# Optimization experiments

Hardware: AMD Instinct MI355X
Metric: run time of the kernel (lower is better)

## Reference

```python
"""One inference step (1 layer) of a hybrid decoder with parallel head groups (Hymba-style).

Each layer:  h = RMSNorm(x);  z = h @ W_in  (one combined projection, columns split into
  [attention q | k | v | conformer GLU value | GLU gate]);
  group B: sliding-window GQA (window 128) with QK-RMSNorm, rotary (theta 1e4, full head dim)
           and learned per-head attention sinks, banded 128-blocks for the prompt;
  group A: Conformer conv module: GLU -> causal depthwise conv (width 31) -> LayerNorm over
           channels -> swish;
  x = x + concat(attn_out, conv_out) @ W_out   (one output projection; it also serves as the
           Conformer's final pointwise projection);
  x = x + relu(RMSNorm(x) @ W_up)^2 @ W_down   (squared-ReLU MLP, hidden 4*D_MODEL).

Inputs: x_prompt (BATCH, SEQ, D_MODEL), x_sample (DEC_BATCH, DEC_SEQ, D_MODEL),
  cache_k / cache_v (DEPTH, DEC_BATCH, WIN_BUF, N_KV_HEADS, HEAD_DIM)  (last WIN_BUF rotated, normed keys / values,
     row j = position PAST_LEN - WIN_BUF + j),
  state_conv (DEPTH, DEC_BATCH, CONV_WIDTH-1, CONV_CH)  (last 30 GLU-output rows), then the weights.
Output tuple:
  y_prompt (BATCH, SEQ, D_MODEL), y_sample (DEC_BATCH, DEC_SEQ, D_MODEL),
  new_k_prompt, new_v_prompt (DEPTH, BATCH, min(WINDOW, SEQ), N_KV_HEADS, HEAD_DIM),
  new_conv_prompt (DEPTH, BATCH, CONV_WIDTH-1, CONV_CH),
  new_k_sample, new_v_sample (DEPTH, DEC_BATCH, WIN_BUF, N_KV_HEADS, HEAD_DIM),
  new_conv_sample (DEPTH, DEC_BATCH, CONV_WIDTH-1, CONV_CH).
"""
import jax, jax.numpy as jnp
from jax import lax

D_MODEL = 2048
BATCH = 4
SEQ = 2048
DEPTH = 1
DEC_BATCH = 32
DEC_SEQ = 1
PAST_LEN = 16384

MIX_WIDTH = D_MODEL
ATTN_WIDTH = MIX_WIDTH // 2
CONV_CH = MIX_WIDTH - ATTN_WIDTH
HEAD_DIM = 64
N_HEADS = ATTN_WIDTH // HEAD_DIM
N_KV_HEADS = 4
GROUP = N_HEADS // N_KV_HEADS
KV_DIM = N_KV_HEADS * HEAD_DIM
WINDOW = 128
CONV_WIDTH = 31
D_FF = 4 * D_MODEL
ROPE_THETA = 10000.0
EPS = 1e-6
IN_COLS = ATTN_WIDTH + 2 * KV_DIM + 2 * CONV_CH
NEG = -1e30


def rms_norm(x, g):
    xf = x.astype(jnp.float32)
    y = xf * lax.rsqrt(jnp.mean(xf * xf, axis=-1, keepdims=True) + EPS)
    return (y * g.astype(jnp.float32)).astype(x.dtype)


def layer_norm(x, g, b):
    xf = x.astype(jnp.float32)
    mu = jnp.mean(xf, axis=-1, keepdims=True)
    xc = xf - mu
    y = xc * lax.rsqrt(jnp.mean(xc * xc, axis=-1, keepdims=True) + EPS)
    return (y * g.astype(jnp.float32) + b.astype(jnp.float32)).astype(x.dtype)


def rope(x, pos):
    half = HEAD_DIM // 2
    inv = ROPE_THETA ** (-jnp.arange(half, dtype=jnp.float32) / half)
    ang = pos.astype(jnp.float32)[:, None] * inv[None, :]
    cos = jnp.cos(ang)[:, None, :]
    sin = jnp.sin(ang)[:, None, :]
    xf = x.astype(jnp.float32)
    x1, x2 = xf[..., :half], xf[..., half:]
    return jnp.concatenate([x1 * cos - x2 * sin, x2 * cos + x1 * sin], axis=-1).astype(x.dtype)


def softmax_with_sink(s, sinks, mask):
    sink = sinks.astype(jnp.float32).reshape(N_KV_HEADS, GROUP, 1, 1)
    s = jnp.where(mask, s, NEG)
    m = jnp.maximum(jnp.max(s, axis=-1, keepdims=True), sink)
    p = jnp.exp(s - m)
    return p / (jnp.sum(p, axis=-1, keepdims=True) + jnp.exp(sink - m))


def attn_prompt(q, k, v, sinks):
    B, S = q.shape[0], q.shape[1]
    NB = S // WINDOW
    qb = q.reshape(B, NB, WINDOW, N_KV_HEADS, GROUP, HEAD_DIM)
    kb = k.reshape(B, NB, WINDOW, N_KV_HEADS, HEAD_DIM)
    vb = v.reshape(B, NB, WINDOW, N_KV_HEADS, HEAD_DIM)
    pad = ((0, 0), (1, 0), (0, 0), (0, 0), (0, 0))
    kk = jnp.concatenate([jnp.pad(kb, pad)[:, :-1], kb], axis=2)
    vv = jnp.concatenate([jnp.pad(vb, pad)[:, :-1], vb], axis=2)
    s = jnp.einsum('bnqkgd,bnskd->bnkgqs', qb, kk,
                   preferred_element_type=jnp.float32) * (HEAD_DIM ** -0.5)
    qi = jnp.arange(WINDOW)[:, None] + WINDOW
    kj = jnp.arange(2 * WINDOW)[None, :]
    diff = qi - kj
    band = (diff >= 0) & (diff < WINDOW)
    blk = jnp.arange(NB)[:, None, None]
    valid = (blk > 0) | (kj[None] >= WINDOW)
    mask = (band[None] & valid)[None, :, None, None]
    p = softmax_with_sink(s, sinks, mask)
    o = jnp.einsum('bnkgqs,bnskd->bnqkgd', p.astype(v.dtype), vv)
    return o.reshape(B, S, N_HEADS * HEAD_DIM)


def attn_sample(q, k, v, k_buf, v_buf, sinks):
    B, DS = q.shape[0], q.shape[1]
    WB = k_buf.shape[1]
    kk = jnp.concatenate([k_buf, k], axis=1)
    vv = jnp.concatenate([v_buf, v], axis=1)
    qg = q.reshape(B, DS, N_KV_HEADS, GROUP, HEAD_DIM)
    s = jnp.einsum('bqkgd,bskd->bkgqs', qg, kk,
                   preferred_element_type=jnp.float32) * (HEAD_DIM ** -0.5)
    q_pos = PAST_LEN + jnp.arange(DS)
    k_pos = PAST_LEN - WB + jnp.arange(WB + DS)
    diff = q_pos[:, None] - k_pos[None, :]
    mask = (diff >= 0) & (diff < WINDOW)
    p = softmax_with_sink(s, sinks, mask)
    o = jnp.einsum('bkgqs,bskd->bqkgd', p.astype(v.dtype), vv)
    return o.reshape(B, DS, N_HEADS * HEAD_DIM), kk[:, -WB:], vv[:, -WB:]


def causal_dwconv(u, buf, w, b):
    full = jnp.concatenate([buf, u], axis=1)
    y = lax.conv_general_dilated(full, w[:, None, :], window_strides=(1,), padding='VALID',
                                 dimension_numbers=('NWC', 'WIO', 'NWC'),
                                 feature_group_count=CONV_CH)
    return y + b, full[:, -(CONV_WIDTH - 1):]


def layer(x, pos, k_buf, v_buf, c_buf, norm_mix_g, w_in, q_norm_g, k_norm_g, sinks,
          conv_w, conv_b, conv_ln_g, conv_ln_b, w_out, norm_mlp_g, w_up, w_down, is_prompt):
    B, S = x.shape[0], x.shape[1]
    h = rms_norm(x, norm_mix_g)
    z = h @ w_in
    q = z[..., :ATTN_WIDTH].reshape(B, S, N_HEADS, HEAD_DIM)
    k = z[..., ATTN_WIDTH:ATTN_WIDTH + KV_DIM].reshape(B, S, N_KV_HEADS, HEAD_DIM)
    v = z[..., ATTN_WIDTH + KV_DIM:ATTN_WIDTH + 2 * KV_DIM].reshape(B, S, N_KV_HEADS, HEAD_DIM)
    u_val = z[..., ATTN_WIDTH + 2 * KV_DIM:ATTN_WIDTH + 2 * KV_DIM + CONV_CH]
    u_gate = z[..., ATTN_WIDTH + 2 * KV_DIM + CONV_CH:]
    q = rope(rms_norm(q, q_norm_g), pos)
    k = rope(rms_norm(k, k_norm_g), pos)
    if is_prompt:
        a = attn_prompt(q, k, v, sinks)
        wb = min(WINDOW, S)
        new_k, new_v = k[:, -wb:], v[:, -wb:]
    else:
        a, new_k, new_v = attn_sample(q, k, v, k_buf, v_buf, sinks)
    u = u_val * jax.nn.sigmoid(u_gate)
    c, new_c = causal_dwconv(u, c_buf, conv_w, conv_b)
    c = jax.nn.silu(layer_norm(c, conv_ln_g, conv_ln_b))
    x = x + jnp.concatenate([a, c], axis=-1) @ w_out
    hm = rms_norm(x, norm_mlp_g)
    x = x + jnp.square(jax.nn.relu(hm @ w_up)) @ w_down
    return x, new_k, new_v, new_c


def setup_inputs(seed: int = 0) -> dict:
    key = jax.random.key(seed)
    ks = jax.random.split(key, 20)
    f32 = jnp.float32
    wb = min(WINDOW, PAST_LEN)
    nrm = lambda k, shp, s: jax.random.normal(k, shp, f32) * s
    return {
        "x_prompt": nrm(ks[0], (BATCH, SEQ, D_MODEL), 1.0),
        "x_sample": nrm(ks[1], (DEC_BATCH, DEC_SEQ, D_MODEL), 1.0),
        "cache_k": nrm(ks[2], (DEPTH, DEC_BATCH, wb, N_KV_HEADS, HEAD_DIM), 1.0),
        "cache_v": nrm(ks[3], (DEPTH, DEC_BATCH, wb, N_KV_HEADS, HEAD_DIM), 1.0),
        "state_conv": nrm(ks[4], (DEPTH, DEC_BATCH, CONV_WIDTH - 1, CONV_CH), 0.5),
        "norm_mix_g": 1.0 + nrm(ks[5], (DEPTH, D_MODEL), 0.02),
        "w_in": nrm(ks[6], (DEPTH, D_MODEL, IN_COLS), D_MODEL ** -0.5),
        "q_norm_g": 1.0 + nrm(ks[7], (DEPTH, HEAD_DIM), 0.02),
        "k_norm_g": 1.0 + nrm(ks[8], (DEPTH, HEAD_DIM), 0.02),
        "sinks": nrm(ks[9], (DEPTH, N_HEADS), 0.5),
        "conv_w": nrm(ks[10], (DEPTH, CONV_WIDTH, CONV_CH), CONV_WIDTH ** -0.5),
        "conv_b": nrm(ks[11], (DEPTH, CONV_CH), 0.02),
        "conv_ln_g": 1.0 + nrm(ks[12], (DEPTH, CONV_CH), 0.02),
        "conv_ln_b": nrm(ks[13], (DEPTH, CONV_CH), 0.02),
        "w_out": nrm(ks[14], (DEPTH, MIX_WIDTH, D_MODEL), MIX_WIDTH ** -0.5),
        "norm_mlp_g": 1.0 + nrm(ks[15], (DEPTH, D_MODEL), 0.02),
        "w_up": nrm(ks[16], (DEPTH, D_MODEL, D_FF), D_MODEL ** -0.5),
        "w_down": nrm(ks[17], (DEPTH, D_FF, D_MODEL), D_FF ** -0.5),
    }


def reference(x_prompt, x_sample, cache_k, cache_v, state_conv, norm_mix_g, w_in, q_norm_g,
              k_norm_g, sinks, conv_w, conv_b, conv_ln_g, conv_ln_b, w_out, norm_mlp_g,
              w_up, w_down):
    pos_p = jnp.arange(x_prompt.shape[1])
    pos_s = PAST_LEN + jnp.arange(x_sample.shape[1])
    zero_conv = jnp.zeros((x_prompt.shape[0], CONV_WIDTH - 1, CONV_CH), x_prompt.dtype)
    xp, xs = x_prompt, x_sample
    kp, vp, cp, ksm, vsm, csm = [], [], [], [], [], []
    for l in range(DEPTH):
        w = (norm_mix_g[l], w_in[l], q_norm_g[l], k_norm_g[l], sinks[l], conv_w[l], conv_b[l],
             conv_ln_g[l], conv_ln_b[l], w_out[l], norm_mlp_g[l], w_up[l], w_down[l])
        xp, nk, nv, nc = layer(xp, pos_p, None, None, zero_conv, *w, is_prompt=True)
        kp.append(nk); vp.append(nv); cp.append(nc)
        xs, nk, nv, nc = layer(xs, pos_s, cache_k[l], cache_v[l], state_conv[l], *w,
                               is_prompt=False)
        ksm.append(nk); vsm.append(nv); csm.append(nc)
    new_k_prompt = jnp.stack(kp)
    new_v_prompt = jnp.stack(vp)
    new_conv_prompt = jnp.stack(cp)
    new_k_sample = jnp.stack(ksm)
    new_v_sample = jnp.stack(vsm)
    new_conv_sample = jnp.stack(csm)
    return (xp, xs, new_k_prompt, new_v_prompt, new_conv_prompt, new_k_sample, new_v_sample, new_conv_sample)
```

## Files before the change

kernel.hip:

```cpp
#include <hip/hip_runtime.h>
#include <hip/hip_cooperative_groups.h>
#include <cstdio>
#include <cstdint>
namespace cg = cooperative_groups;
#define MK_N_LAUNCHES 1
namespace pg8 {
#define PG8_LAS __attribute__((address_space(3)))
typedef unsigned short bf16_t;
typedef short bf16x8 __attribute__((ext_vector_type(8)));
typedef float f32x4 __attribute__((ext_vector_type(4)));
typedef unsigned u32x4 __attribute__((ext_vector_type(4)));
constexpr int BM = 256, BK = 64, HALF = 128, HTB = HALF * BK * 2  , STAGE_BYTES = 8 * HTB, NXCD = 8, WGM = 8;

__host__ __device__ __forceinline__ int lds_byte(int r, int c) { const int st = (r >> 4) * 2 + (c >> 5), rr = r & 15, cc = c & 31, ob = rr * 64 + cc * 2; return st * 1024 + (ob ^ (((ob >> 9) & 1) << 5)); }
__host__ __device__ __forceinline__ void stage_rc(int b, int& R, int& C) { const int st = b / 1024, sb = b % 1024, swz = sb ^ (((sb >> 9) & 1) << 5); R = (st >> 1) * 16 + swz / 64; C = (st & 1) * 32 + (swz % 64) / 2; }
__host__ __device__ __forceinline__ int perm32(int rho) { const int n = rho >> 4, i = rho & 15; return 8 * (i >> 2) + 4 * n + (i & 3); }

struct Unit { int pm, pn; };
struct Gemm { const bf16_t* A; const bf16_t* Bt; int M, N, K; };

struct StaticOrder {
    int nM, nN, nwg, G, c;
    __host__ __device__ void init(int M, int N, int G_, int c_) { nM = M / BM; nN = N / BM; nwg = nM * nN; G = G_; c = c_; }
    __host__ __device__ bool next(int i, Unit& u) const {
// ... 303 lines not shown
                        v4u w; w.x = pk2(v0[0], v0[1]); w.y = pk2(v0[2], v0[3]); w.z = pk2(v1[0], v1[1]); w.w = pk2(v1[2], v1[3]);
                        *(v4u*)(V + (size_t)r * 256 + 64 * wc + 32 * bj + 8 * fq) = w;
                        if (s >= SEQ - 128) {
                            float* o = out + O_VP + ((size_t)(b * 128 + s - (SEQ - 128)) * 4 + wc) * 64 + 32 * bj + 8 * fq;
                            *(f32x4*)o = v0; *(f32x4*)(o + 4) = v1;
                        }
                    }
                }
        } else {
            const int ch = 128 * (pn - 6) + 32 * wc + 8 * fq;
#pragma unroll
            for (int ai = 0; ai < 2; ++ai)
#pragma unroll
                for (int m = 0; m < 4; ++m) {
                    const int r = rbase + ai * 128 + m * 16, s = r & (SEQ - 1), b = r >> 11;
                    const f32x4 a0 = acc[ai][0][m][0], a1 = acc[ai][0][m][1], g0 = acc[ai][1][m][0], g1 = acc[ai][1][m][1];
                    f32x4 u0, u1;
#pragma unroll
                    for (int j = 0; j < 4; ++j) { u0[j] = a0[j] * sigmoidf_(g0[j]); u1[j] = a1[j] * sigmoidf_(g1[j]); }
                    v4u w; w.x = pk2(u0[0], u0[1]); w.y = pk2(u0[2], u0[3]); w.z = pk2(u1[0], u1[1]); w.w = pk2(u1[2], u1[3]);
                    *(v4u*)(U + (size_t)r * 1024 + ch) = w;
                    if (s >= SEQ - 30) {
                        float* o = out + O_CP + (size_t)(b * 30 + s - (SEQ - 30)) * 1024 + ch;
                        *(f32x4*)o = u0; *(f32x4*)(o + 4) = u1;
                    }
                }
        }
    }
};
struct Epi3 {
    static constexpr bool PERM = true, AFTER_DRAIN = false;
    const float* xp; float* Y; bf16* X1G; const float* gm; float* SSQ;
    __device__ __forceinline__ void operator()(const f32x4 (&acc)[2][2][4][2], const Unit& u, int wr, int wc, int fr, int fq) const {
        const int rbase = u.pm * 256 + wr * 64 + fr, col0 = u.pn * 256 + wc * 32 + 8 * fq;
        f32x4 gv[2][2];
#pragma unroll
        for (int bj = 0; bj < 2; ++bj)
#pragma unroll
            for (int n = 0; n < 2; ++n) gv[bj][n] = *(const f32x4*)(gm + col0 + bj * 128 + 4 * n);
#pragma unroll
        for (int ai = 0; ai < 2; ++ai)
#pragma unroll
            for (int m = 0; m < 4; ++m) {
                const int r = rbase + ai * 128 + m * 16; float ss = 0.f;
#pragma unroll
                for (int bj = 0; bj < 2; ++bj) {
                    const size_t off = (size_t)r * DM + col0 + bj * 128;
                    const f32x4 v0 = acc[ai][bj][m][0] + *(const f32x4*)(xp + off), v1 = acc[ai][bj][m][1] + *(const f32x4*)(xp + off + 4);
                    *(f32x4*)(Y + off) = v0; *(f32x4*)(Y + off + 4) = v1;
                    ss += dot4(v0, v0) + dot4(v1, v1);
                    const f32x4 h0 = v0 * gv[bj][0], h1 = v1 * gv[bj][1];
                    v4u w; w.x = pk2(h0[0], h0[1]); w.y = pk2(h0[2], h0[3]); w.z = pk2(h1[0], h1[1]); w.w = pk2(h1[2], h1[3]);
                    *(v4u*)(X1G + off) = w;
                }
                ss += __shfl_xor(ss, 16); ss += __shfl_xor(ss, 32);
                if (fq == 0) atomicAdd(SSQ + r, ss);
            }
    }
};
struct Epi4 {
    static constexpr bool PERM = true, AFTER_DRAIN = false;
    float* SSQ; bf16* H;
    __device__ __forceinline__ void operator()(const f32x4 (&acc)[2][2][4][2], const Unit& u, int wr, int wc, int fr, int fq) const {
        const int rbase = u.pm * 256 + wr * 64 + fr, col0 = u.pn * 256 + wc * 32 + 8 * fq;
#pragma unroll
        for (int ai = 0; ai < 2; ++ai)
#pragma unroll
            for (int m = 0; m < 4; ++m) {
                const int r = rbase + ai * 128 + m * 16;
                const float rstd = rsqrtf(__hip_atomic_load(SSQ + r, __ATOMIC_RELAXED, __HIP_MEMORY_SCOPE_AGENT) * (1.0f / DM) + EPS);
#pragma unroll
                for (int bj = 0; bj < 2; ++bj) {
                    f32x4 v0 = acc[ai][bj][m][0] * rstd, v1 = acc[ai][bj][m][1] * rstd;
#pragma unroll
                    for (int j = 0; j < 4; ++j) { v0[j] = fmaxf(v0[j], 0.f); v0[j] *= v0[j]; v1[j] = fmaxf(v1[j], 0.f); v1[j] *= v1[j]; }
                    v4u w; w.x = pk2(v0[0], v0[1]); w.y = pk2(v0[2], v0[3]); w.z = pk2(v1[0], v1[1]); w.w = pk2(v1[2], v1[3]);
                    *(v4u*)(H + (size_t)r * FF + col0 + bj * 128) = w;
                }
            }
    }
};
struct Epi5 {
    static constexpr bool PERM = true, AFTER_DRAIN = false;
    float* Y;
    __device__ __forceinline__ void operator()(const f32x4 (&acc)[2][2][4][2], const Unit& u, int wr, int wc, int fr, int fq) const {
        const int rbase = u.pm * 256 + wr * 64 + fr, col0 = u.pn * 256 + wc * 32 + 8 * fq;
#pragma unroll
        for (int ai = 0; ai < 2; ++ai)
#pragma unroll
            for (int m = 0; m < 4; ++m) {
                const int r = rbase + ai * 128 + m * 16;
#pragma unroll
                for (int bj = 0; bj < 2; ++bj) {
                    float* p = Y + (size_t)r * DM + col0 + bj * 128;
                    const f32x4 v0 = acc[ai][bj][m][0] + *(const f32x4*)p, v1 = acc[ai][bj][m][1] + *(const f32x4*)(p + 4);
                    *(f32x4*)p = v0; *(f32x4*)(p + 4) = v1;
                }
            }
    }
};

template <class EpiS>
__device__ __forceinline__ void skinny_phase(LAS unsigned char* lds, const bf16* As, const bf16* Bt, int N, int K, int start, int stride, const EpiS& E) {
    const int tid = threadIdx.x, wave = __builtin_amdgcn_readfirstlane(tid >> 6), lane = tid & 63, fr = lane & 15, fq = lane >> 4;
    LAS float* red = (LAS float*)lds;
    const int kw = K >> 3, kb = wave * kw;
    for (int unit = start; unit < (N >> 4); unit += stride) {
        f32x4 a0 = {0.f, 0.f, 0.f, 0.f}, a1 = {0.f, 0.f, 0.f, 0.f};
        const bf16* bp = Bt + (size_t)(16 * unit + fr) * K + kb + 8 * fq;
        const bf16* ap0 = As + (size_t)fr * K + kb + 8 * fq;
        const bf16* ap1 = ap0 + (size_t)16 * K;
#pragma unroll 4
        for (int k = 0; k < kw; k += 32) {
            const bf16x8 b = *(const bf16x8*)(bp + k), x0 = *(const bf16x8*)(ap0 + k), x1 = *(const bf16x8*)(ap1 + k);
            a0 = __builtin_amdgcn_mfma_f32_16x16x32_bf16(b, x0, a0, 0, 0, 0);
            a1 = __builtin_amdgcn_mfma_f32_16x16x32_bf16(b, x1, a1, 0, 0, 0);
        }
        *(LAS f32x4*)(red + (wave * 2 + 0) * 256 + lane * 4) = a0;
        *(LAS f32x4*)(red + (wave * 2 + 1) * 256 + lane * 4) = a1;
        __syncthreads();
        const int row = tid >> 4, cj = tid & 15, idx = (row >> 4) * 256 + ((row & 15) + 16 * (cj >> 2)) * 4 + (cj & 3);
        float s = 0.f;
#pragma unroll
        for (int w = 0; w < 8; ++w) s += red[w * 512 + idx];
        E(row, 16 * unit + cj, s);
        __syncthreads();
    }
}
struct EpiS1 { float* ZS; __device__ __forceinline__ void operator()(int row, int col, float v) const { ZS[row * INC + win_logical_col(col)] = v; } };
struct EpiS3 { const float* xs; float* Y; bf16* X1G; const float* gm; float* SSQ;
    __device__ __forceinline__ void operator()(int row, int col, float v) const {
        const float x1 = xs[row * DM + col] + v; Y[(size_t)(MP + row) * DM + col] = x1; X1G[(size_t)(MP + row) * DM + col] = (bf16)f2bf(x1 * gm[col]);
        float ss = x1 * x1; ss += __shfl_xor(ss, 1); ss += __shfl_xor(ss, 2); ss += __shfl_xor(ss, 4); ss += __shfl_xor(ss, 8);
        if ((threadIdx.x & 15) == 0) atomicAdd(SSQ + MP + row, ss);
    } };
struct EpiS4 { float* SSQ; bf16* H;
    __device__ __forceinline__ void operator()(int row, int col, float v) const {
        const float rstd = rsqrtf(__hip_atomic_load(SSQ + MP + row, __ATOMIC_RELAXED, __HIP_MEMORY_SCOPE_AGENT) * (1.0f / DM) + EPS);
        float h = fmaxf(v * rstd, 0.f); h *= h; H[(size_t)(MP + row) * FF + col] = (bf16)f2bf(h);
    } };
struct EpiS5 { float* Y; __device__ __forceinline__ void operator()(int row, int col, float v) const { float* p = Y + (size_t)(MP + row) * DM + col; *p = *p + v; } };

__device__ __forceinline__ void p0_transpose_item(const float* W, int K, int N, bf16* WT, int k0, int n0, int drow0, LAS float* scr, int lane) {
#pragma unroll 8
    for (int i = 0; i < 32; ++i) { const int kk = 2 * i + (lane >> 5); scr[kk * 33 + (lane & 31)] = W[(size_t)(k0 + kk) * N + n0 + (lane & 31)]; }
    LDS_WAIT(); asm volatile("" ::: "memory");
    const int c = lane & 7;
#pragma unroll
    for (int j = 0; j < 4; ++j) { const int n = (lane >> 3) + 8 * j; const LAS float* s = scr + (8 * c) * 33 + n;
        v4u o; o.x = pk2(s[0 * 33], s[1 * 33]); o.y = pk2(s[2 * 33], s[3 * 33]); o.z = pk2(s[4 * 33], s[5 * 33]); o.w = pk2(s[6 * 33], s[7 * 33]);
        *(v4u*)(WT + (size_t)(drow0 + n) * K + k0 + 8 * c) = o; }
    LDS_WAIT(); asm volatile("" ::: "memory");
}
__device__ __forceinline__ void rms_row_to_bf16(const float* xrow, const float* g, bf16* orow, int lane) {
    const f32x4* xr = (const f32x4*)xrow + lane; const f32x4* gr = (const f32x4*)g + lane;
    f32x4 v[8]; float s = 0.f;
#pragma unroll
    for (int j = 0; j < 8; ++j) { v[j] = xr[64 * j]; s += dot4(v[j], v[j]); }
    const float rstd = rsqrtf(wave_sum(s) * (1.0f / DM) + EPS);
    v2u* o8 = (v2u*)orow + lane;
#pragma unroll
    for (int j = 0; j < 8; ++j) { const f32x4 y = v[j] * rstd * gr[64 * j]; v2u w; w.x = pk2(y[0], y[1]); w.y = pk2(y[2], y[3]); o8[64 * j] = w; }
}

constexpr int KS_STRIDE = 72, VT_STRIDE = 276, KS_BYTES = 272 * KS_STRIDE * 2, VT_BYTES = 64 * VT_STRIDE * 2;
__device__ __forceinline__ void attn_unit(LAS unsigned char* lds, int b, int nb, int kh, const bf16* Q, const bf16* Kb, const bf16* Vb, bf16* MIX, const float* sinks,
                                          int tid, int wave, int lane) {
    LAS bf16* Ks = (LAS bf16*)lds; LAS bf16* Vt = (LAS bf16*)(lds + KS_BYTES);
    const int fr = lane & 15, fq = lane >> 4;
#pragma unroll
    for (int p = 0; p < 4; ++p) {
        const int idx = p * 512 + tid, key = idx >> 3, c = idx & 7, s = 128 * (nb - 1) + key;
        v4u kv = {0u, 0u, 0u, 0u}, vv = {0u, 0u, 0u, 0u};
        if (s >= 0) { const size_t off = (size_t)(b * SEQ + s) * 256 + 64 * kh + 8 * c; kv = *(const v4u*)(Kb + off); vv = *(const v4u*)(Vb + off); }
        *(LAS v4u*)(Ks + key * KS_STRIDE + 8 * c) = kv;
        LAS bf16* vp = Vt + (8 * c) * VT_STRIDE + key;
        vp[0 * VT_STRIDE] = (bf16)(vv.x & 0xffffu); vp[1 * VT_STRIDE] = (bf16)(vv.x >> 16); vp[2 * VT_STRIDE] = (bf16)(vv.y & 0xffffu); vp[3 * VT_STRIDE] = (bf16)(vv.y >> 16);
        vp[4 * VT_STRIDE] = (bf16)(vv.z & 0xffffu); vp[5 * VT_STRIDE] = (bf16)(vv.z >> 16); vp[6 * VT_STRIDE] = (bf16)(vv.w & 0xffffu); vp[7 * VT_STRIDE] = (bf16)(vv.w >> 16);
    }
    if (tid < 144) *(LAS v4u*)(Ks + 256 * KS_STRIDE + tid * 8) = (v4u){0u, 0u, 0u, 0u};
    for (int i = tid; i < 64 * 20; i += 512) Vt[(i / 20) * VT_STRIDE + 256 + (i % 20)] = 0;
    __syncthreads();
    const int g = wave >> 1, h = 4 * kh + g; const float sink = sinks[h];
#pragma unroll 1
    for (int qi = 0; qi < 4; ++qi) {
        const int qt = 4 * (wave & 1) + qi, i0 = 16 * qt;
        const size_t r = (size_t)b * SEQ + 128 * nb + i0 + fr;
        bf16x8 qf[2];
        qf[0] = *(const bf16x8*)(Q + r * 1024 + 64 * h + 8 * fq); qf[1] = *(const bf16x8*)(Q + r * 1024 + 64 * h + 32 + 8 * fq);
        f32x4 S[10];
#pragma unroll
        for (int t = 0; t < 10; ++t) {
            S[t] = (f32x4){0.f, 0.f, 0.f, 0.f};
#pragma unroll
            for (int ks = 0; ks < 2; ++ks) {
                const bf16x8 kf = *(const LAS bf16x8*)(Ks + (16 * (qt + t) + fr) * KS_STRIDE + 32 * ks + 8 * fq);
                S[t] = __builtin_amdgcn_mfma_f32_16x16x32_bf16(kf, qf[ks], S[t], 0, 0, 0);
            }
        }
        float mx = sink;
#pragma unroll
        for (int t = 0; t < 10; ++t)
#pragma unroll
            for (int j = 0; j < 4; ++j) {
                const int rel = 16 * t + 4 * fq + j - fr;
                const bool ok = rel >= 1 && rel <= 128 && (nb > 0 || (i0 + 16 * t + 4 * fq + j) >= 128);
                S[t][j] = ok ? S[t][j] : -1e30f; mx = fmaxf(mx, S[t][j]);
            }
        mx = fmaxf(mx, __shfl_xor(mx, 16)); mx = fmaxf(mx, __shfl_xor(mx, 32));
        float sum = 0.f;
#pragma unroll
        for (int t = 0; t < 10; ++t)
#pragma unroll
            for (int j = 0; j < 4; ++j) { S[t][j] = __expf(S[t][j] - mx); sum += S[t][j]; }
        sum += __shfl_xor(sum, 16); sum += __shfl_xor(sum, 32); sum += __expf(sink - mx);
        const float inv = 1.0f / sum;
        f32x4 O[4];
#pragma unroll
        for (int dt = 0; dt < 4; ++dt) O[dt] = (f32x4){0.f, 0.f, 0.f, 0.f};
#pragma unroll
        for (int k2 = 0; k2 < 5; ++k2) {
            v4u pw; pw.x = pk2(S[2 * k2][0], S[2 * k2][1]); pw.y = pk2(S[2 * k2][2], S[2 * k2][3]); pw.z = pk2(S[2 * k2 + 1][0], S[2 * k2 + 1][1]); pw.w = pk2(S[2 * k2 + 1][2], S[2 * k2 + 1][3]);
            const bf16x8 pf = __builtin_bit_cast(bf16x8, pw);
#pragma unroll
            for (int dt = 0; dt < 4; ++dt) {
                const LAS bf16* vp = Vt + (16 * dt + fr) * VT_STRIDE + 16 * (qt + 2 * k2) + 4 * fq;
                const v2u lo = *(const LAS v2u*)vp, hi = *(const LAS v2u*)(vp + 16);
                v4u vw; vw.x = lo.x; vw.y = lo.y; vw.z = hi.x; vw.w = hi.y;
                O[dt] = __builtin_amdgcn_mfma_f32_16x16x32_bf16(__builtin_bit_cast(bf16x8, vw), pf, O[dt], 0, 0, 0);
            }
        }
#pragma unroll
        for (int dt = 0; dt < 4; ++dt) {
            v2u w; w.x = pk2(O[dt][0] * inv, O[dt][1] * inv); w.y = pk2(O[dt][2] * inv, O[dt][3] * inv);
            *(v2u*)(MIX + r * DM + 64 * h + 16 * dt + 4 * fq) = w;
        }
    }
    __syncthreads();
}

__device__ __forceinline__ void conv_unit(LAS unsigned char* lds, int b, int tb, const bf16* U, bf16* MIX, const float* cw, const float* cb, const float* lg, const float* lb,
                                          int tid, int wave, int lane) {
    LAS unsigned* tile = (LAS unsigned*)lds;
    LAS float* red = (LAS float*)(lds + 62 * 2048);
    LAS float* fin = red + 512;
    const int s0 = 32 * tb;
    for (int i = tid; i < 62 * 128; i += 512) {
        const int row = i >> 7, c16 = i & 127, s = s0 - 30 + row;
        v4u v = {0u, 0u, 0u, 0u};
        if (s >= 0) v = *(const v4u*)(U + (size_t)(b * SEQ + s) * 1024 + 8 * c16);
        *(LAS v4u*)(tile + row * 512 + 4 * c16) = v;
    }
    f32x2 w[31];
#pragma unroll
    for (int j = 0; j < 31; ++j) w[j] = *(const f32x2*)(cw + j * 1024 + 2 * tid);
    const f32x2 bias = *(const f32x2*)(cb + 2 * tid);
    __syncthreads();
    const f32x2 g = *(const f32x2*)(lg + 2 * tid), be = *(const f32x2*)(lb + 2 * tid);
#pragma unroll 1
    for (int hf = 0; hf < 2; ++hf) {
        f32x2 c[16];
#pragma unroll
        for (int q = 0; q < 2; ++q) {
#pragma unroll
            for (int o = 0; o < 8; ++o) c[8 * q + o] = bias;
#pragma unroll
            for (int rr = 0; rr < 38; ++rr) {
                const unsigned pv = tile[(16 * hf + 8 * q + rr) * 512 + tid];
                const f32x2 v = {bf2f(pv & 0xffffu), bf2f(pv >> 16)};
#pragma unroll
                for (int o = 0; o < 8; ++o) { const int j = rr - o; if (j >= 0 && j <= 30) c[8 * q + o] = c[8 * q + o] + w[j] * v; }
            }
#pragma unroll
            for (int o = 0; o < 8; ++o) {
                const f32x2 x = c[8 * q + o];
                const float s1 = wave_sum(x[0] + x[1]), s2 = wave_sum(x[0] * x[0] + x[1] * x[1]);
                if (lane == 0) { red[(wave * 16 + 8 * q + o) * 2] = s1; red[(wave * 16 + 8 * q + o) * 2 + 1] = s2; }
            }
        }
        __syncthreads();
        if (tid < 32) { float s = 0.f;
#pragma unroll
            for (int wv = 0; wv < 8; ++wv) s += red[wv * 32 + tid];
            fin[tid] = s; }
        __syncthreads();
#pragma unroll
        for (int t = 0; t < 16; ++t) {
            const float mean = fin[2 * t] * (1.0f / CCH), var = fin[2 * t + 1] * (1.0f / CCH) - mean * mean, rstd = rsqrtf(fmaxf(var, 0.f) + EPS);
            const f32x2 y = (c[t] - mean) * rstd * g + be;
            const float o0 = y[0] * sigmoidf_(y[0]), o1 = y[1] * sigmoidf_(y[1]);
            *(unsigned*)(MIX + (size_t)(b * SEQ + s0 + 16 * hf + t) * DM + 1024 + 2 * tid) = pk2(o0, o1);
        }
    }
    __syncthreads();
}

__device__ __forceinline__ void sample_mixer(LAS unsigned char* lds, int b, const float* ZS, const float* cache_k, const float* cache_v, const float* state,
                                             const float* gq, const float* gk, const float* sinks, const float* cw, const float* cb, const float* lg, const float* lb,
                                             const float* cosT, const float* sinT, float* out, bf16* MIX, int tid, int wave, int lane) {
    LAS float* zs = (LAS float*)lds;
    LAS float* qs = zs + 3584;
    LAS float* kn = qs + 1024;
    LAS float* vn = kn + 256;
    LAS float* sc = vn + 256;
    LAS float* rd = sc + 2048;
    for (int i = tid; i < INC; i += 512) zs[i] = ZS[b * INC + i];
    __syncthreads();
    for (int hh = wave; hh < 20; hh += 8) {
        const int base = hh < 16 ? 64 * hh : 1024 + 64 * (hh - 16);
        const float x = zs[base + lane];
        const float rstd = rsqrtf(wave_sum(x * x) * (1.0f / 64.0f) + EPS);
        const float y = x * rstd * (hh < 16 ? gq : gk)[lane];
        const float p = __shfl_xor(y, 32);
        const float co = cosT[2048 * 32 + (lane & 31)], si = sinT[2048 * 32 + (lane & 31)];
        const float o = lane < 32 ? y * co - p * si : y * co + p * si;
        if (hh < 16) qs[hh * 64 + lane] = o * 0.125f;
        else { kn[(hh - 16) * 64 + lane] = o; out[O_KS + ((size_t)(b * 128 + 127) * 4 + (hh - 16)) * 64 + lane] = o; }
    }
    if (tid < 256) { const float vv = zs[1280 + tid]; vn[tid] = vv; out[O_VS + (size_t)(b * 128 + 127) * 256 + tid] = vv; }
    __syncthreads();
    {
        const int jj = tid >> 2, kh = tid & 3, j = jj + 1;
        float d0 = 0.f, d1 = 0.f, d2 = 0.f, d3 = 0.f;
        const LAS float* q0 = qs + (4 * kh) * 64;
        if (j < 128) {
            const f32x4* kr = (const f32x4*)(cache_k + ((size_t)(b * 128 + j) * 4 + kh) * 64);
#pragma unroll 4
            for (int d4 = 0; d4 < 16; ++d4) { const f32x4 kv = kr[d4];
                d0 += dot4(kv, *(const LAS f32x4*)(q0 + 4 * d4)); d1 += dot4(kv, *(const LAS f32x4*)(q0 + 64 + 4 * d4));
                d2 += dot4(kv, *(const LAS f32x4*)(q0 + 128 + 4 * d4)); d3 += dot4(kv, *(const LAS f32x4*)(q0 + 192 + 4 * d4)); }
        } else {
#pragma unroll 4
            for (int d4 = 0; d4 < 16; ++d4) { const f32x4 kv = *(const LAS f32x4*)(kn + kh * 64 + 4 * d4);
                d0 += dot4(kv, *(const LAS f32x4*)(q0 + 4 * d4)); d1 += dot4(kv, *(const LAS f32x4*)(q0 + 64 + 4 * d4));
                d2 += dot4(kv, *(const LAS f32x4*)(q0 + 128 + 4 * d4)); d3 += dot4(kv, *(const LAS f32x4*)(q0 + 192 + 4 * d4)); }
        }
        sc[(4 * kh + 0) * 128 + jj] = d0; sc[(4 * kh + 1) * 128 + jj] = d1; sc[(4 * kh + 2) * 128 + jj] = d2; sc[(4 * kh + 3) * 128 + jj] = d3;
    }
    __syncthreads();
    for (int h = 2 * wave; h < 2 * wave + 2; ++h) {
        const float a = sc[h * 128 + lane], c2 = sc[h * 128 + 64 + lane], sink = sinks[h];
        const float m = fmaxf(wave_max(fmaxf(a, c2)), sink);
        const float pa = __expf(a - m), pb = __expf(c2 - m);
        const float den = wave_sum(pa + pb) + __expf(sink - m), inv = 1.0f / den;
        sc[h * 128 + lane] = pa * inv; sc[h * 128 + 64 + lane] = pb * inv;
    }
    __syncthreads();
    {
        const int d = tid & 63;
#pragma unroll
        for (int hi = 0; hi < 2; ++hi) {
            const int h = (tid >> 6) + 8 * hi, kh = h >> 2; float o = 0.f;
            const float* vb = cache_v + ((size_t)(b * 128) * 4 + kh) * 64 + d;
#pragma unroll 8
            for (int jj = 0; jj < 127; ++jj) o += sc[h * 128 + jj] * vb[(size_t)(jj + 1) * 256];
            o += sc[h * 128 + 127] * vn[kh * 64 + d];
            MIX[(size_t)(MP + b) * DM + 64 * h + d] = (bf16)f2bf(o);
        }
    }
    {
        const int ch = 2 * tid;
        const float u0 = zs[1536 + ch] * sigmoidf_(zs[2560 + ch]), u1 = zs[1536 + ch + 1] * sigmoidf_(zs[2560 + ch + 1]);
        *(f32x2*)(out + O_CS + (size_t)(b * 30 + 29) * 1024 + ch) = (f32x2){u0, u1};
        f32x2 c = *(const f32x2*)(cb + ch);
#pragma unroll 6
        for (int j = 0; j < 30; ++j) c = c + *(const f32x2*)(cw + j * 1024 + ch) * *(const f32x2*)(state + (size_t)(b * 30 + j) * 1024 + ch);
        c = c + *(const f32x2*)(cw + 30 * 1024 + ch) * (f32x2){u0, u1};
        const float s1 = wave_sum(c[0] + c[1]), s2 = wave_sum(c[0] * c[0] + c[1] * c[1]);
        if (lane == 0) { rd[wave * 2] = s1; rd[wave * 2 + 1] = s2; }
        __syncthreads();
        float t1 = 0.f, t2 = 0.f;
#pragma unroll
        for (int wv = 0; wv < 8; ++wv) { t1 += rd[wv * 2]; t2 += rd[wv * 2 + 1]; }
        const float mean = t1 * (1.0f / CCH), var = t2 * (1.0f / CCH) - mean * mean, rstd = rsqrtf(fmaxf(var, 0.f) + EPS);
        const f32x2 y = (c - mean) * rstd * *(const f32x2*)(lg + ch) + *(const f32x2*)(lb + ch);
        *(unsigned*)(MIX + (size_t)(MP + b) * DM + 1024 + ch) = pk2(y[0] * sigmoidf_(y[0]), y[1] * sigmoidf_(y[1]));
    }
    __syncthreads();
}

#ifndef MK_CG_SEAMS
#define MK_CG_SEAMS 1
#endif
struct Args { const float* in[18]; float* out; unsigned char* ws; int ph_lo, ph_hi; };
__global__ void __launch_bounds__(NWAVES * 64, 2) mk_fwd(Args args) {
    extern __shared__ __attribute__((aligned(16))) unsigned char lds_raw[];
    LAS unsigned char* lds = (LAS unsigned char*)lds_raw;
    const int tid = threadIdx.x, lane = tid & 63, wave = __builtin_amdgcn_readfirstlane(tid >> 6);
    const int G = gridDim.x, bx = blockIdx.x;
    const int vcu = (G % 8 == 0) ? (bx % 8) * (G / 8) + bx / 8 : bx;
    unsigned char* ws = args.ws;
    const float *xp = args.in[0], *xs = args.in[1], *cache_k = args.in[2], *cache_v = args.in[3], *state = args.in[4], *g_mix = args.in[5], *w_in = args.in[6],
                *gq = args.in[7], *gk = args.in[8], *sinks = args.in[9], *conv_w = args.in[10], *conv_b = args.in[11], *ln_g = args.in[12], *ln_b = args.in[13],
                *w_out = args.in[14], *g_mlp = args.in[15], *w_up = args.in[16], *w_down = args.in[17];
    float* out = args.out;
    float* SSQ = (float*)(ws + WS_SSQ); float* cosT = (float*)(ws + WS_COS); float* sinT = (float*)(ws + WS_SIN); float* ZS = (float*)(ws + WS_ZS);
    bf16 *WinT = (bf16*)(ws + WS_WIN), *WoutT = (bf16*)(ws + WS_WOUT), *WupT = (bf16*)(ws + WS_WUP), *WdnT = (bf16*)(ws + WS_WDN);
    bf16 *X1G = (bf16*)(ws + WS_X1G), *HID = (bf16*)(ws + WS_HID), *XN = (bf16*)(ws + WS_XN), *Qb = (bf16*)(ws + WS_Q), *Kb = (bf16*)(ws + WS_K), *Vb = (bf16*)(ws + WS_V),
         *Ub = (bf16*)(ws + WS_U), *MIX = (bf16*)(ws + WS_MIX);
    for (int u = tid; u < (LDS_BYTES - LDSCTL_OFF) / 4; u += NWAVES * 64) ((LAS unsigned*)(lds + LDSCTL_OFF))[u] = 0u;
    __syncthreads();
    volatile LAS unsigned* MISC = (volatile LAS unsigned*)(lds + MISC_OFF);
    XcdBarrier bar; bar.bar = (unsigned*)(ws + WS_CTL) + CW_BAR; bar.x = 0; bar.st = nullptr;
    if (MK_N_LAUNCHES == 1) bar = xcd_barrier_post((unsigned*)(ws + WS_CTL) + CW_BAR, MISC + 8);
#define GRID_BAR(seam) do { if (MK_N_LAUNCHES == 1) { if ((MK_CG_SEAMS >> (seam)) & 1) cg::this_grid().sync(); else xcd_barrier(bar); } } while (0)
    const int lo = args.ph_lo, hi = args.ph_hi;
#define IN(k) (lo <= (k) && (k) < hi)

    if (IN(0)) {
        LAS float* scr = (LAS float*)(lds + wave * 16384);
        const int gw = vcu * NWAVES + wave, NGW = G * NWAVES;
        constexpr int I_IN = (DM / 64) * (INC / 32), I_OUT = (DM / 64) * (DM / 32), I_UP = (DM / 64) * (FF / 32), I_DN = (FF / 64) * (DM / 32), NITEMS = I_IN + I_OUT + I_UP + I_DN;
        for (int it = gw; it < NITEMS; it += NGW) {
            int r = it;
            if (r < I_IN) { const int kb = r / (INC / 32), nb = r % (INC / 32); p0_transpose_item(w_in, DM, INC, WinT, 64 * kb, 32 * nb, 32 * win_dst_group(nb), scr, lane); continue; } r -= I_IN;
            if (r < I_OUT) { const int kb = r / (DM / 32), nb = r % (DM / 32); p0_transpose_item(w_out, DM, DM, WoutT, 64 * kb, 32 * nb, 32 * nb, scr, lane); continue; } r -= I_OUT;
            if (r < I_UP) { const int kb = r / (FF / 32), nb = r % (FF / 32); p0_transpose_item(w_up, DM, FF, WupT, 64 * kb, 32 * nb, 32 * nb, scr, lane); continue; } r -= I_UP;
            { const int kb = r / (DM / 32), nb = r % (DM / 32); p0_transpose_item(w_down, FF, DM, WdnT, 64 * kb, 32 * nb, 32 * nb, scr, lane); }
        }
        for (int m = gw; m < MT; m += NGW) rms_row_to_bf16(m < MP ? xp + (size_t)m * DM : xs + (size_t)(m - MP) * DM, g_mix, XN + (size_t)m * DM, lane);
        const int gt = vcu * (NWAVES * 64) + tid, NT = G * NWAVES * 64;
        for (int i = gt; i < 2049 * 32; i += NT) {
            const int pos = i >> 5, k = i & 31; double inv = 1.0;
            for (int j = 0; j < k; ++j) inv *= 0.7498942093324559;
            const float ang = (pos == 2048 ? 16384.0f : (float)pos) * (float)inv;
            double rev = (double)ang * 0.15915494309189535; rev -= __builtin_rint(rev);
            const float rf = (float)rev;
            cosT[i] = __builtin_amdgcn_cosf(rf); sinT[i] = __builtin_amdgcn_sinf(rf);
        }
        for (int i = gt; i < 32 * 8128; i += NT) { const int b = i / 8128, o = i % 8128;
            ((f32x4*)(out + O_KS + (size_t)b * 32768))[o] = ((const f32x4*)(cache_k + (size_t)b * 32768 + 256))[o];
            ((f32x4*)(out + O_VS + (size_t)b * 32768))[o] = ((const f32x4*)(cache_v + (size_t)b * 32768 + 256))[o]; }
        for (int i = gt; i < 32 * 7424; i += NT) { const int b = i / 7424, o = i % 7424;
            ((f32x4*)(out + O_CS + (size_t)b * 30720))[o] = ((const f32x4*)(state + (size_t)b * 30720 + 1024))[o]; }
        if (IN(1)) GRID_BAR(0);
    }
    if (IN(1)) {
        pg8::Gemm g{XN, WinT, MP, INC, DM}; pg8::StaticOrder S; S.init(MP, INC, G, bx);
        Epi1 E{Qb, Kb, Vb, Ub, out, gq, gk, cosT, sinT};
        pg8::gemm_phase<Epi1, pg8::StaticOrder, true, true>(lds, g, S, E);
        EpiS1 ES{ZS};
        skinny_phase(lds, XN + (size_t)MP * DM, WinT, INC, DM, G - 1 - bx, G, ES);
        if (IN(2)) GRID_BAR(1);
    }
    if (IN(2)) {
        for (int a = bx; a < 256; a += G) attn_unit(lds, a >> 6, (a >> 2) & 15, a & 3, Qb, Kb, Vb, MIX, sinks, tid, wave, lane);
        for (int c = bx; c < 256; c += G) conv_unit(lds, c >> 6, c & 63, Ub, MIX, conv_w, conv_b, ln_g, ln_b, tid, wave, lane);
        for (int b = G - 1 - bx; b < MS; b += G) sample_mixer(lds, b, ZS, cache_k, cache_v, state, gq, gk, sinks, conv_w, conv_b, ln_g, ln_b, cosT, sinT, out, MIX, tid, wave, lane);
        if (IN(3)) GRID_BAR(2);
    }
    if (IN(3)) {
        pg8::Gemm g{MIX, WoutT, MP, DM, DM}; pg8::StaticOrder S; S.init(MP, DM, G, bx);
        Epi3 E{xp, out + O_YP, X1G, g_mlp, SSQ};
        pg8::gemm_phase<Epi3, pg8::StaticOrder, true, true>(lds, g, S, E);
        EpiS3 ES{xs, out + O_YP, X1G, g_mlp, SSQ};
        skinny_phase(lds, MIX + (size_t)MP * DM, WoutT, DM, DM, G - 1 - bx, G, ES);
        if (IN(4)) GRID_BAR(3);
    }
    if (IN(4)) {
        pg8::Gemm g{X1G, WupT, MP, FF, DM}; pg8::StaticOrder S; S.init(MP, FF, G, bx);
        Epi4 E{SSQ, HID};
        pg8::gemm_phase<Epi4, pg8::StaticOrder, true, true>(lds, g, S, E);
        EpiS4 ES{SSQ, HID};
        skinny_phase(lds, X1G + (size_t)MP * DM, WupT, FF, DM, G - 1 - bx, G, ES);
        if (IN(5)) GRID_BAR(4);
    }
    if (IN(5)) {
        pg8::Gemm g{HID, WdnT, MP, DM, FF}; pg8::StaticOrder S; S.init(MP, DM, G, bx);
        Epi5 E{out + O_YP};
        pg8::gemm_phase<Epi5, pg8::StaticOrder, true, true>(lds, g, S, E);
        EpiS5 ES{out + O_YP};
        skinny_phase(lds, HID + (size_t)MP * FF, WdnT, DM, FF, G - 1 - bx, G, ES);
    }
#undef IN
}

extern "C" void kernel_launch(void* const* d_in, const int* in_sizes, int n_in, void* d_out, int out_size, void* d_ws, size_t ws_size, hipStream_t stream) {
    static int grid = 0;
    if (grid == 0) {
        if (n_in != 18 || (size_t)out_size != O_END || ws_size < WS_END) { fprintf(stderr, "kernel_launch: unexpected shapes: n_in %d out %d ws %zu\n", n_in, out_size, ws_size); grid = -1; return; }
        int dev = 0, cus = 0, per_cu = 0;
        if (hipGetDevice(&dev) != hipSuccess || hipDeviceGetAttribute(&cus, hipDeviceAttributeMultiprocessorCount, dev) != hipSuccess) { grid = -1; return; }
        if (hipFuncSetAttribute((const void*)mk_fwd, hipFuncAttributeMaxDynamicSharedMemorySize, LDS_BYTES) != hipSuccess) { fprintf(stderr, "kernel_launch: hipFuncSetAttribute failed\n"); grid = -1; return; }
        if (hipOccupancyMaxActiveBlocksPerMultiprocessor(&per_cu, (const void*)mk_fwd, NWAVES * 64, LDS_BYTES) != hipSuccess || per_cu < 1) { fprintf(stderr, "kernel_launch: occupancy query says %d\n", per_cu); (void)hipGetLastError(); grid = -1; return; }
        grid = cus;
    }
    if (grid < 0) return;
    (void)hipMemsetAsync((char*)d_ws + WS_CTL, 0, CTL_ZERO_BYTES, stream);
    Args a{};
    for (int i = 0; i < 18; ++i) a.in[i] = (const float*)d_in[i];
    a.out = (float*)d_out; a.ws = (unsigned char*)d_ws;
#if MK_N_LAUNCHES == 1
    a.ph_lo = 0; a.ph_hi = 6;
    void* params[] = {&a};
    hipError_t e = hipLaunchCooperativeKernel((const void*)mk_fwd, dim3(grid), dim3(NWAVES * 64), params, LDS_BYTES, stream);
    if (e != hipSuccess) fprintf(stderr, "kernel_launch: cooperative launch failed: %s (grid %d)\n", hipGetErrorString(e), grid);
#else
    for (int p = 0; p < 6; ++p) { a.ph_lo = p; a.ph_hi = p + 1; hipLaunchKernelGGL(mk_fwd, dim3(grid), dim3(NWAVES * 64), LDS_BYTES, stream, a); }
#endif
}
```

Measured before the change: 888.0 us.

## Move up/down weight conversion into GEMM1 slack CTAs and pipeline transpose loads

Phase 0 now converts only W_in and W_out to transposed bf16. The W_up and W_down conversion moves into phase 1 and runs on CTAs left idle by the GEMM tile count. The transpose loop is software-pipelined with non-temporal prefetch of the next item. Separately, the decode V-accumulation is split across waves with an LDS partial reduction, grid seams default to the custom XCD barrier instead of cg sync, and some unroll factors change. Debug hooks (dry-run scaling, duplicate-phase launches) are added but inactive by default; the risk is phase 1 running longer if the slack CTAs are not truly idle.

```diff
diff --git a/kernel.hip b/kernel.hip
--- a/kernel.hip
+++ b/kernel.hip
@@ -409,7 +409,7 @@
 };
 struct Epi5 {
     static constexpr bool PERM = true, AFTER_DRAIN = false;
-    float* Y;
+    float* Y; float sc;
     __device__ __forceinline__ void operator()(const f32x4 (&acc)[2][2][4][2], const Unit& u, int wr, int wc, int fr, int fq) const {
         const int rbase = u.pm * 256 + wr * 64 + fr, col0 = u.pn * 256 + wc * 32 + 8 * fq;
 #pragma unroll
@@ -420,7 +420,7 @@
 #pragma unroll
                 for (int bj = 0; bj < 2; ++bj) {
                     float* p = Y + (size_t)r * DM + col0 + bj * 128;
-                    const f32x4 v0 = acc[ai][bj][m][0] + *(const f32x4*)p, v1 = acc[ai][bj][m][1] + *(const f32x4*)(p + 4);
+                    const f32x4 v0 = acc[ai][bj][m][0] * sc + *(const f32x4*)p, v1 = acc[ai][bj][m][1] * sc + *(const f32x4*)(p + 4);
                     *(f32x4*)p = v0; *(f32x4*)(p + 4) = v1;
                 }
             }
@@ -466,19 +466,50 @@
         const float rstd = rsqrtf(__hip_atomic_load(SSQ + MP + row, __ATOMIC_RELAXED, __HIP_MEMORY_SCOPE_AGENT) * (1.0f / DM) + EPS);
         float h = fmaxf(v * rstd, 0.f); h *= h; H[(size_t)(MP + row) * FF + col] = (bf16)f2bf(h);
     } };
-struct EpiS5 { float* Y; __device__ __forceinline__ void operator()(int row, int col, float v) const { float* p = Y + (size_t)(MP + row) * DM + col; *p = *p + v; } };
-
-__device__ __forceinline__ void p0_transpose_item(const float* W, int K, int N, bf16* WT, int k0, int n0, int drow0, LAS float* scr, int lane) {
-#pragma unroll 8
-    for (int i = 0; i < 32; ++i) { const int kk = 2 * i + (lane >> 5); scr[kk * 33 + (lane & 31)] = W[(size_t)(k0 + kk) * N + n0 + (lane & 31)]; }
-    LDS_WAIT(); asm volatile("" ::: "memory");
-    const int c = lane & 7;
-#pragma unroll
-    for (int j = 0; j < 4; ++j) { const int n = (lane >> 3) + 8 * j; const LAS float* s = scr + (8 * c) * 33 + n;
-        v4u o; o.x = pk2(s[0 * 33], s[1 * 33]); o.y = pk2(s[2 * 33], s[3 * 33]); o.z = pk2(s[4 * 33], s[5 * 33]); o.w = pk2(s[6 * 33], s[7 * 33]);
-        *(v4u*)(WT + (size_t)(drow0 + n) * K + k0 + 8 * c) = o; }
-    LDS_WAIT(); asm volatile("" ::: "memory");
-}
+struct EpiS5 { float* Y; float sc; __device__ __forceinline__ void operator()(int row, int col, float v) const { float* p = Y + (size_t)(MP + row) * DM + col; *p = *p + v * sc; } };
+
+template <class Dec>
+__device__ __forceinline__ void cvt_items(LAS float* scr, int first, int total, int stride, int lane, const Dec& D) {
+    const int r8 = lane >> 3, c4 = lane & 7;
+    int it = first; if (it >= total) return;
+    const float* src; bf16* dst; int N, K;
+    D(it, src, N, dst, K);
+    f32x4 v[8], vn[8];
+#pragma unroll
+    for (int i = 0; i < 8; ++i) v[i] = __builtin_nontemporal_load((const f32x4*)(src + (size_t)(r8 + 8 * i) * N + 4 * c4));
+    for (;;) {
+        const int nx = it + stride; const bool has = nx < total;
+        const float* src2 = src; bf16* dst2 = dst; int N2 = N, K2 = K;
+        if (has) { D(nx, src2, N2, dst2, K2);
+#pragma unroll
+            for (int i = 0; i < 8; ++i) vn[i] = __builtin_nontemporal_load((const f32x4*)(src2 + (size_t)(r8 + 8 * i) * N2 + 4 * c4)); }
+#pragma unroll
+        for (int i = 0; i < 8; ++i) { LAS float* s = scr + (r8 + 8 * i) * 33 + 4 * c4; s[0] = v[i][0]; s[1] = v[i][1]; s[2] = v[i][2]; s[3] = v[i][3]; }
+        LDS_WAIT(); asm volatile("" ::: "memory");
+        const int c = lane & 7;
+#pragma unroll
+        for (int j = 0; j < 4; ++j) { const int n = (lane >> 3) + 8 * j; const LAS float* s = scr + (8 * c) * 33 + n;
+            v4u o; o.x = pk2(s[0 * 33], s[1 * 33]); o.y = pk2(s[2 * 33], s[3 * 33]); o.z = pk2(s[4 * 33], s[5 * 33]); o.w = pk2(s[6 * 33], s[7 * 33]);
+            *(v4u*)(dst + (size_t)n * K + 8 * c) = o; }
+        LDS_WAIT(); asm volatile("" ::: "memory");
+        if (!has) break;
+#pragma unroll
+        for (int i = 0; i < 8; ++i) v[i] = vn[i];
+        dst = dst2; K = K2; it = nx;
+    }
+}
+struct DecP0 { const float *w_in, *w_out; bf16 *WinT, *WoutT;
+    __device__ __forceinline__ void operator()(int it, const float*& src, int& N, bf16*& dst, int& K) const {
+        constexpr int I_IN = (DM / 64) * (INC / 32);
+        if (it < I_IN) { const int kb = it / (INC / 32), nb = it % (INC / 32); src = w_in + (size_t)(64 * kb) * INC + 32 * nb; N = INC; K = DM; dst = WinT + (size_t)(32 * win_dst_group(nb)) * DM + 64 * kb; }
+        else { const int r = it - I_IN, kb = r / (DM / 32), nb = r % (DM / 32); src = w_out + (size_t)(64 * kb) * DM + 32 * nb; N = DM; K = DM; dst = WoutT + (size_t)(32 * nb) * DM + 64 * kb; }
+    } };
+struct DecP1 { const float *w_up, *w_down; bf16 *WupT, *WdnT;
+    __device__ __forceinline__ void operator()(int it, const float*& src, int& N, bf16*& dst, int& K) const {
+        constexpr int I_UP = (DM / 64) * (FF / 32);
+        if (it < I_UP) { const int kb = it / (FF / 32), nb = it % (FF / 32); src = w_up + (size_t)(64 * kb) * FF + 32 * nb; N = FF; K = DM; dst = WupT + (size_t)(32 * nb) * DM + 64 * kb; }
+        else { const int r = it - I_UP, kb = r / (DM / 32), nb = r % (DM / 32); src = w_down + (size_t)(64 * kb) * DM + 32 * nb; N = DM; K = FF; dst = WdnT + (size_t)(32 * nb) * FF + 64 * kb; }
+    } };
 __device__ __forceinline__ void rms_row_to_bf16(const float* xrow, const float* g, bf16* orow, int lane) {
     const f32x4* xr = (const f32x4*)xrow + lane; const f32x4* gr = (const f32x4*)g + lane;
     f32x4 v[8]; float s = 0.f;
@@ -631,6 +662,7 @@
     LAS float* vn = kn + 256;
     LAS float* sc = vn + 256;
     LAS float* rd = sc + 2048;
+    LAS float* part = rd + 16;
     for (int i = tid; i < INC; i += 512) zs[i] = ZS[b * INC + i];
     __syncthreads();
     for (int hh = wave; hh < 20; hh += 8) {
@@ -652,7 +684,7 @@
         const LAS float* q0 = qs + (4 * kh) * 64;
         if (j < 128) {
             const f32x4* kr = (const f32x4*)(cache_k + ((size_t)(b * 128 + j) * 4 + kh) * 64);
-#pragma unroll 4
+#pragma unroll
             for (int d4 = 0; d4 < 16; ++d4) { const f32x4 kv = kr[d4];
                 d0 += dot4(kv, *(const LAS f32x4*)(q0 + 4 * d4)); d1 += dot4(kv, *(const LAS f32x4*)(q0 + 64 + 4 * d4));
                 d2 += dot4(kv, *(const LAS f32x4*)(q0 + 128 + 4 * d4)); d3 += dot4(kv, *(const LAS f32x4*)(q0 + 192 + 4 * d4)); }
@@ -674,14 +706,26 @@
     }
     __syncthreads();
     {
-        const int d = tid & 63;
+        const int d = tid & 63, kg = wave;
+#pragma unroll 1
+        for (int kh = 0; kh < 4; ++kh) {
+            float vv[16];
+#pragma unroll
+            for (int t = 0; t < 16; ++t) { const int jj = 16 * kg + t;
+                vv[t] = (jj < 127) ? cache_v[((size_t)(b * 128 + jj + 1) * 4 + kh) * 64 + d] : vn[kh * 64 + d]; }
+            float a0 = 0.f, a1 = 0.f, a2 = 0.f, a3 = 0.f;
+            const LAS float* sp = sc + (4 * kh) * 128 + 16 * kg;
+#pragma unroll
+            for (int t = 0; t < 16; ++t) { a0 += sp[t] * vv[t]; a1 += sp[128 + t] * vv[t]; a2 += sp[256 + t] * vv[t]; a3 += sp[384 + t] * vv[t]; }
+            LAS float* pp = part + (kg * 16 + 4 * kh) * 64 + d;
+            pp[0] = a0; pp[64] = a1; pp[128] = a2; pp[192] = a3;
+        }
+        __syncthreads();
 #pragma unroll
         for (int hi = 0; hi < 2; ++hi) {
-            const int h = (tid >> 6) + 8 * hi, kh = h >> 2; float o = 0.f;
-            const float* vb = cache_v + ((size_t)(b * 128) * 4 + kh) * 64 + d;
-#pragma unroll 8
-            for (int jj = 0; jj < 127; ++jj) o += sc[h * 128 + jj] * vb[(size_t)(jj + 1) * 256];
-            o += sc[h * 128 + 127] * vn[kh * 64 + d];
+            const int h = (tid >> 6) + 8 * hi; float o = 0.f;
+#pragma unroll
+            for (int k8 = 0; k8 < 8; ++k8) o += part[(k8 * 16 + h) * 64 + d];
             MIX[(size_t)(MP + b) * DM + 64 * h + d] = (bf16)f2bf(o);
         }
     }
@@ -690,7 +734,7 @@
         const float u0 = zs[1536 + ch] * sigmoidf_(zs[2560 + ch]), u1 = zs[1536 + ch + 1] * sigmoidf_(zs[2560 + ch + 1]);
         *(f32x2*)(out + O_CS + (size_t)(b * 30 + 29) * 1024 + ch) = (f32x2){u0, u1};
         f32x2 c = *(const f32x2*)(cb + ch);
-#pragma unroll 6
+#pragma unroll 15
         for (int j = 0; j < 30; ++j) c = c + *(const f32x2*)(cw + j * 1024 + ch) * *(const f32x2*)(state + (size_t)(b * 30 + j) * 1024 + ch);
         c = c + *(const f32x2*)(cw + 30 * 1024 + ch) * (f32x2){u0, u1};
         const float s1 = wave_sum(c[0] + c[1]), s2 = wave_sum(c[0] * c[0] + c[1] * c[1]);
@@ -706,10 +750,14 @@
     __syncthreads();
 }
 
+#ifndef MK_DUP
+#define MK_DUP (-1)
+#endif
+#define REPS(k)
 #ifndef MK_CG_SEAMS
-#define MK_CG_SEAMS 1
+#define MK_CG_SEAMS 0
 #endif
-struct Args { const float* in[18]; float* out; unsigned char* ws; int ph_lo, ph_hi; };
+struct Args { const float* in[18]; float* out; unsigned char* ws; int ph_lo, ph_hi, dry, pad; };
 __global__ void __launch_bounds__(NWAVES * 64, 2) mk_fwd(Args args) {
     extern __shared__ __attribute__((aligned(16))) unsigned char lds_raw[];
     LAS unsigned char* lds = (LAS unsigned char*)lds_raw;
@@ -732,19 +780,13 @@
     if (MK_N_LAUNCHES == 1) bar = xcd_barrier_post((unsigned*)(ws + WS_CTL) + CW_BAR, MISC + 8);
 #define GRID_BAR(seam) do { if (MK_N_LAUNCHES == 1) { if ((MK_CG_SEAMS >> (seam)) & 1) cg::this_grid().sync(); else xcd_barrier(bar); } } while (0)
     const int lo = args.ph_lo, hi = args.ph_hi;
+    if (args.pad == 0x5eed) cg::this_grid().sync();
 #define IN(k) (lo <= (k) && (k) < hi)
 
-    if (IN(0)) {
+    if (IN(0)) { REPS(0) {
         LAS float* scr = (LAS float*)(lds + wave * 16384);
         const int gw = vcu * NWAVES + wave, NGW = G * NWAVES;
-        constexpr int I_IN = (DM / 64) * (INC / 32), I_OUT = (DM / 64) * (DM / 32), I_UP = (DM / 64) * (FF / 32), I_DN = (FF / 64) * (DM / 32), NITEMS = I_IN + I_OUT + I_UP + I_DN;
-        for (int it = gw; it < NITEMS; it += NGW) {
-            int r = it;
-            if (r < I_IN) { const int kb = r / (INC / 32), nb = r % (INC / 32); p0_transpose_item(w_in, DM, INC, WinT, 64 * kb, 32 * nb, 32 * win_dst_group(nb), scr, lane); continue; } r -= I_IN;
-            if (r < I_OUT) { const int kb = r / (DM / 32), nb = r % (DM / 32); p0_transpose_item(w_out, DM, DM, WoutT, 64 * kb, 32 * nb, 32 * nb, scr, lane); continue; } r -= I_OUT;
-            if (r < I_UP) { const int kb = r / (FF / 32), nb = r % (FF / 32); p0_transpose_item(w_up, DM, FF, WupT, 64 * kb, 32 * nb, 32 * nb, scr, lane); continue; } r -= I_UP;
-            { const int kb = r / (DM / 32), nb = r % (DM / 32); p0_transpose_item(w_down, FF, DM, WdnT, 64 * kb, 32 * nb, 32 * nb, scr, lane); }
-        }
+        { const DecP0 D{w_in, w_out, WinT, WoutT}; cvt_items(scr, gw, (DM / 64) * (INC / 32) + (DM / 64) * (DM / 32), NGW, lane, D); }
         for (int m = gw; m < MT; m += NGW) rms_row_to_bf16(m < MP ? xp + (size_t)m * DM : xs + (size_t)(m - MP) * DM, g_mix, XN + (size_t)m * DM, lane);
         const int gt = vcu * (NWAVES * 64) + tid, NT = G * NWAVES * 64;
         for (int i = gt; i < 2049 * 32; i += NT) {
@@ -760,43 +802,52 @@
             ((f32x4*)(out + O_VS + (size_t)b * 32768))[o] = ((const f32x4*)(cache_v + (size_t)b * 32768 + 256))[o]; }
         for (int i = gt; i < 32 * 7424; i += NT) { const int b = i / 7424, o = i % 7424;
             ((f32x4*)(out + O_CS + (size_t)b * 30720))[o] = ((const f32x4*)(state + (size_t)b * 30720 + 1024))[o]; }
+        }
         if (IN(1)) GRID_BAR(0);
     }
-    if (IN(1)) {
+    if (IN(1)) { REPS(1) {
         pg8::Gemm g{XN, WinT, MP, INC, DM}; pg8::StaticOrder S; S.init(MP, INC, G, bx);
         Epi1 E{Qb, Kb, Vb, Ub, out, gq, gk, cosT, sinT};
         pg8::gemm_phase<Epi1, pg8::StaticOrder, true, true>(lds, g, S, E);
         EpiS1 ES{ZS};
-        skinny_phase(lds, XN + (size_t)MP * DM, WinT, INC, DM, G - 1 - bx, G, ES);
+        skinny_phase(lds, XN + (size_t)MP * DM, WinT, INC, DM, bx, G, ES);
+        {
+            const int nfull = ((MP / 256) * (INC / 256)) % G, nsl = nfull ? G - nfull : G;
+            const bool slack = nfull ? bx >= nfull : true;
+            if (slack) { const DecP1 D{w_up, w_down, WupT, WdnT}; cvt_items((LAS float*)(lds + wave * 16384), (bx - (G - nsl)) * NWAVES + wave, (DM / 64) * (FF / 32) + (FF / 64) * (DM / 32), nsl * NWAVES, lane, D); }
+        }
+        }
         if (IN(2)) GRID_BAR(1);
     }
-    if (IN(2)) {
+    if (IN(2)) { REPS(2) {
         for (int a = bx; a < 256; a += G) attn_unit(lds, a >> 6, (a >> 2) & 15, a & 3, Qb, Kb, Vb, MIX, sinks, tid, wave, lane);
         for (int c = bx; c < 256; c += G) conv_unit(lds, c >> 6, c & 63, Ub, MIX, conv_w, conv_b, ln_g, ln_b, tid, wave, lane);
         for (int b = G - 1 - bx; b < MS; b += G) sample_mixer(lds, b, ZS, cache_k, cache_v, state, gq, gk, sinks, conv_w, conv_b, ln_g, ln_b, cosT, sinT, out, MIX, tid, wave, lane);
+        }
         if (IN(3)) GRID_BAR(2);
     }
     if (IN(3)) {
         pg8::Gemm g{MIX, WoutT, MP, DM, DM}; pg8::StaticOrder S; S.init(MP, DM, G, bx);
-        Epi3 E{xp, out + O_YP, X1G, g_mlp, SSQ};
+        Epi3 E{xp, out + O_YP, X1G, g_mlp, args.dry ? SSQ + 16384 : SSQ};
         pg8::gemm_phase<Epi3, pg8::StaticOrder, true, true>(lds, g, S, E);
-        EpiS3 ES{xs, out + O_YP, X1G, g_mlp, SSQ};
+        EpiS3 ES{xs, out + O_YP, X1G, g_mlp, args.dry ? SSQ + 16384 : SSQ};
         skinny_phase(lds, MIX + (size_t)MP * DM, WoutT, DM, DM, G - 1 - bx, G, ES);
         if (IN(4)) GRID_BAR(3);
     }
-    if (IN(4)) {
+    if (IN(4)) { REPS(4) {
         pg8::Gemm g{X1G, WupT, MP, FF, DM}; pg8::StaticOrder S; S.init(MP, FF, G, bx);
         Epi4 E{SSQ, HID};
         pg8::gemm_phase<Epi4, pg8::StaticOrder, true, true>(lds, g, S, E);
         EpiS4 ES{SSQ, HID};
         skinny_phase(lds, X1G + (size_t)MP * DM, WupT, FF, DM, G - 1 - bx, G, ES);
+        }
         if (IN(5)) GRID_BAR(4);
     }
     if (IN(5)) {
         pg8::Gemm g{HID, WdnT, MP, DM, FF}; pg8::StaticOrder S; S.init(MP, DM, G, bx);
-        Epi5 E{out + O_YP};
+        Epi5 E{out + O_YP, args.dry ? 0.f : 1.f};
         pg8::gemm_phase<Epi5, pg8::StaticOrder, true, true>(lds, g, S, E);
-        EpiS5 ES{out + O_YP};
+        EpiS5 ES{out + O_YP, args.dry ? 0.f : 1.f};
         skinny_phase(lds, HID + (size_t)MP * FF, WdnT, DM, FF, G - 1 - bx, G, ES);
     }
 #undef IN
@@ -823,6 +874,6 @@
     hipError_t e = hipLaunchCooperativeKernel((const void*)mk_fwd, dim3(grid), dim3(NWAVES * 64), params, LDS_BYTES, stream);
     if (e != hipSuccess) fprintf(stderr, "kernel_launch: cooperative launch failed: %s (grid %d)\n", hipGetErrorString(e), grid);
 #else
-    for (int p = 0; p < 6; ++p) { a.ph_lo = p; a.ph_hi = p + 1; hipLaunchKernelGGL(mk_fwd, dim3(grid), dim3(NWAVES * 64), LDS_BYTES, stream, a); }
+    for (int p = 0; p < 6; ++p) for (int rep = 0; rep < (p == MK_DUP ? 2 : 1); ++rep) { a.ph_lo = p; a.ph_hi = p + 1; a.dry = (p == MK_DUP && rep == 0 && (p == 3 || p == 5)) ? 1 : 0; hipLaunchKernelGGL(mk_fwd, dim3(grid), dim3(NWAVES * 64), LDS_BYTES, stream, a); }
 #endif
 }
```

New measurement: 826.2 us. 7.0% less time.
